# Optimization experiments

Measured on AMD Instinct MI355X. Metric: run time of the kernel, lower is better.

Reference implementation:

```python
import math
import jax, jax.numpy as jnp
from jax import lax

D_MODEL = 1024
BATCH = 8
SEQ = 4096
DEPTH = 2

HEAD_DIM = 64
ROPE_THETA = 500000.0
ROPE_FRAC = 4
QBLK = 128
EPS = 1e-6

DIFF_HEADS = 4
DIFF_DC = HEAD_DIM // 2
DIFF_DV = HEAD_DIM
MLSTM_HEADS = 4
MLSTM_DQK = HEAD_DIM
MLSTM_DV = HEAD_DIM
MLSTM_CHUNK = 64
CONV_W = 4
SB_HEADS = 4
SB_D = HEAD_DIM
DSA_HEADS = 4
DSA_D = HEAD_DIM
IDX_HEADS = 8
IDX_D = 32
DSA_TOPK_MAX = 256
N_BRANCH = 4
BRANCH_W = 4 * HEAD_DIM
D_FF = 2816

IN_COLS = (
    ("diff_q", DIFF_HEADS * 2 * DIFF_DC),
    ("diff_k", DIFF_HEADS * 2 * DIFF_DC),
    ("diff_v", DIFF_HEADS * DIFF_DV),
    ("ml_qk", 2 * MLSTM_HEADS * MLSTM_DQK),
    ("ml_v", MLSTM_HEADS * MLSTM_DV),
    ("ml_i", MLSTM_HEADS),
    ("ml_f", MLSTM_HEADS),
    ("ml_o", MLSTM_HEADS * MLSTM_DV),
    ("sb_q", SB_HEADS * SB_D),
    ("sb_k", SB_HEADS * SB_D),
    ("sb_v", SB_HEADS * SB_D),
    ("dsa_q", DSA_HEADS * DSA_D),
    ("dsa_k", DSA_D),
    ("dsa_v", DSA_D),
    ("idx_q", IDX_HEADS * IDX_D),
    ("idx_k", IDX_D),
    ("idx_w", IDX_HEADS),
    ("gates", N_BRANCH * D_MODEL),
)
N_IN = sum(w for _, w in IN_COLS)


def rmsnorm(x, g):
    xf = x.astype(jnp.float32)
    y = xf * lax.rsqrt(jnp.mean(xf * xf, axis=-1, keepdims=True) + EPS)
    return (y * g.astype(jnp.float32)).astype(x.dtype)


def rope(x, pos, rot_dim):
    half = rot_dim // 2
    inv = ROPE_THETA ** (-jnp.arange(half, dtype=jnp.float32) / half)
    ang = pos.astype(jnp.float32)[..., None] * inv
    ang = ang.reshape(ang.shape[:2] + (1,) * (x.ndim - 3) + (half,))
    cos, sin = jnp.cos(ang).astype(x.dtype), jnp.sin(ang).astype(x.dtype)
    x1, x2, rest = x[..., :half], x[..., half:rot_dim], x[..., rot_dim:]
    return jnp.concatenate([x1 * cos - x2 * sin, x1 * sin + x2 * cos, rest], axis=-1)


def split_cols(z):
    out, off = {}, 0
    for name, w in IN_COLS:
        out[name] = z[..., off:off + w]
        off += w
    return out


def causal_mask(q0, q1, strict):
    qpos = jnp.arange(q0, q1)[:, None]
    kpos = jnp.arange(q1)[None, :]
    return (kpos < qpos) if strict else (kpos <= qpos)


def sweep(block_fn, seq):
    return jnp.concatenate([block_fn(q0, q0 + QBLK) for q0 in range(0, seq, QBLK)], axis=1)


def swiglu(h, w_gu, w_down):
    g, u = jnp.split(h @ w_gu, 2, axis=-1)
    return (jax.nn.silu(g) * u) @ w_down


def causal_conv(x, w, b):
    y = lax.conv_general_dilated(x, w[:, None, :].astype(x.dtype), window_strides=(1,),
                                 padding=[(CONV_W - 1, 0)],
                                 dimension_numbers=("NWC", "WIO", "NWC"),
                                 feature_group_count=x.shape[-1])
    return y + b


def diff_attention(c, pos, qk_g, lam_p, head_g, layer_idx):
    B, S, _ = c["diff_q"].shape
    q = c["diff_q"].reshape(B, S, DIFF_HEADS, 2, DIFF_DC)
    k = c["diff_k"].reshape(B, S, DIFF_HEADS, 2, DIFF_DC)
    v = c["diff_v"].reshape(B, S, DIFF_HEADS, DIFF_DV)
    q = rope(rmsnorm(q, qk_g[0]), pos, DIFF_DC // ROPE_FRAC)
    k = rope(rmsnorm(k, qk_g[1]), pos, DIFF_DC // ROPE_FRAC)
    lam_init = 0.8 - 0.6 * math.exp(-0.3 * layer_idx)
    lp = lam_p.astype(jnp.float32)
    lam = jnp.exp(jnp.sum(lp[0] * lp[1])) - jnp.exp(jnp.sum(lp[2] * lp[3])) + lam_init
    scale = DIFF_DC ** -0.5

    def block(q0, q1):
        s = jnp.einsum("bqhcd,bkhcd->bhcqk", q[:, q0:q1], k[:, :q1]).astype(jnp.float32) * scale
        p = jax.nn.softmax(jnp.where(causal_mask(q0, q1, False), s, -jnp.inf), axis=-1)
        a = p[:, :, 0] - lam * p[:, :, 1]
        return jnp.einsum("bhqk,bkhd->bqhd", a.astype(v.dtype), v[:, :q1])

    o = rmsnorm(sweep(block, S), head_g) * (1.0 - lam_init)
    return o.reshape(B, S, DIFF_HEADS * DIFF_DV)


def mlstm_chunkwise(q, k, v, ig, lf):
    B, S, H, DK = q.shape
    DV = v.shape[-1]
    L = MLSTM_CHUNK
    NC = S // L

    def chunks(a):
        a = a.reshape((B, NC, L, H) + a.shape[3:])
        return jnp.moveaxis(a, (1, 3), (0, 2))

    tri = jnp.tril(jnp.ones((L, L), dtype=bool))

    def step(carry, inp):
        C, n, m = carry
        qb, kb, vb, ib, fb = inp
        b = jnp.cumsum(fb, axis=-1)
        dl = jnp.where(tri, b[..., :, None] - b[..., None, :] + ib[..., None, :], -jnp.inf)
        inter = b + m[..., None]
        mt = jnp.maximum(inter, jnp.max(dl, axis=-1))
        dw = jnp.exp(dl - mt[..., None])
        iw = jnp.exp(inter - mt)
        s = jnp.einsum("bhtd,bhsd->bhts", qb, kb) * dw
        num = iw[..., None] * jnp.einsum("bhtd,bhde->bhte", qb, C) + jnp.einsum("bhts,bhse->bhte", s, vb)
        den = iw * jnp.einsum("bhtd,bhd->bht", qb, n) + jnp.sum(s, axis=-1)
        h = num / jnp.maximum(jnp.abs(den), jnp.exp(-mt))[..., None]
        bl = b[..., -1]
        g = bl[..., None] - b + ib
        m_new = jnp.maximum(bl + m, jnp.max(g, axis=-1))
        decay = jnp.exp(bl + m - m_new)
        wk = jnp.exp(g - m_new[..., None])
        C = decay[..., None, None] * C + jnp.einsum("bhs,bhsd,bhse->bhde", wk, kb, vb)
        n = decay[..., None] * n + jnp.einsum("bhs,bhsd->bhd", wk, kb)
        return (C, n, m_new), h

    f32 = jnp.float32
    init = (jnp.zeros((B, H, DK, DV), f32), jnp.zeros((B, H, DK), f32), jnp.zeros((B, H), f32))
    _, hs = lax.scan(step, init, (chunks(q.astype(f32)), chunks(k.astype(f32)), chunks(v.astype(f32)),
                                  chunks(ig), chunks(lf)))
    return jnp.moveaxis(hs, (0, 2), (1, 3)).reshape(B, S, H, DV)


def mlstm(c, conv_w, conv_b, gate_b, head_g):
    B, S, _ = c["ml_v"].shape
    qk = jax.nn.silu(causal_conv(c["ml_qk"], conv_w, conv_b))
    q, k = jnp.split(qk, 2, axis=-1)
    q = q.reshape(B, S, MLSTM_HEADS, MLSTM_DQK) * (MLSTM_DQK ** -0.5)
    k = k.reshape(B, S, MLSTM_HEADS, MLSTM_DQK)
    v = c["ml_v"].reshape(B, S, MLSTM_HEADS, MLSTM_DV)
    gb = gate_b.astype(jnp.float32)
    ig = c["ml_i"].astype(jnp.float32) + gb[0]
    lf = jax.nn.log_sigmoid(c["ml_f"].astype(jnp.float32) + gb[1])
    h = mlstm_chunkwise(q, k, v, ig, lf).astype(c["ml_v"].dtype)
    o = jax.nn.sigmoid(c["ml_o"]).reshape(B, S, MLSTM_HEADS, MLSTM_DV)
    return (o * rmsnorm(h, head_g)).reshape(B, S, MLSTM_HEADS * MLSTM_DV)


def stick_breaking(c):
    B, S, _ = c["sb_q"].shape
    q = c["sb_q"].reshape(B, S, SB_HEADS, SB_D)
    k = c["sb_k"].reshape(B, S, SB_HEADS, SB_D)
    v = c["sb_v"].reshape(B, S, SB_HEADS, SB_D)
    scale = SB_D ** -0.5

    def block(q0, q1):
        z = jnp.einsum("bqhd,bkhd->bhqk", q[:, q0:q1], k[:, :q1]).astype(jnp.float32) * scale
        mask = causal_mask(q0, q1, True)
        log_1m = jnp.where(mask, jax.nn.log_sigmoid(-z), 0.0)
        after = lax.cumsum(log_1m, axis=3, reverse=True) - log_1m
        a = jnp.where(mask, jnp.exp(jax.nn.log_sigmoid(z) + after), 0.0)
        return jnp.einsum("bhqk,bkhd->bqhd", a.astype(v.dtype), v[:, :q1])

    return sweep(block, S).reshape(B, S, SB_HEADS * SB_D)


def dsa(c, pos, qk_g):
    B, S, _ = c["dsa_q"].shape
    q = rope(rmsnorm(c["dsa_q"].reshape(B, S, DSA_HEADS, DSA_D), qk_g[0]), pos, DSA_D // ROPE_FRAC)
    k = rope(rmsnorm(c["dsa_k"], qk_g[1]), pos, DSA_D // ROPE_FRAC)
    v = c["dsa_v"]
    qi = rope(c["idx_q"].reshape(B, S, IDX_HEADS, IDX_D), pos, IDX_D // ROPE_FRAC)
    ki = rope(c["idx_k"], pos, IDX_D // ROPE_FRAC)
    wi = c["idx_w"]
    topk = min(DSA_TOPK_MAX, S // 4)
    scale = DSA_D ** -0.5
    gather = jax.vmap(lambda a, i: a[i])

    def block(q0, q1):
        qpos = jnp.arange(q0, q1)
        r = jax.nn.relu(jnp.einsum("bqhd,bkd->bqhk", qi[:, q0:q1], ki[:, :q1]).astype(jnp.float32))
        score = jnp.einsum("bqh,bqhk->bqk", wi[:, q0:q1].astype(jnp.float32), r)
        score = jnp.where(jnp.arange(q1)[None, None, :] <= qpos[None, :, None], score, -jnp.inf)
        _, sel = lax.top_k(score, min(topk, q1))
        valid = sel <= qpos[None, :, None]
        ks, vs = gather(k, sel), gather(v, sel)
        s = jnp.einsum("bqhd,bqnd->bhqn", q[:, q0:q1], ks).astype(jnp.float32) * scale
        p = jax.nn.softmax(jnp.where(valid[:, None], s, -jnp.inf), axis=-1)
        return jnp.einsum("bhqn,bqnd->bqhd", p.astype(v.dtype), vs)

    return sweep(block, S).reshape(B, S, DSA_HEADS * DSA_D)


def setup_inputs(seed: int = 0) -> dict:
    key = jax.random.key(seed)
    ks = jax.random.split(key, 24)
    nrm = lambda k, shape, s: jax.random.normal(k, shape, jnp.float32) * s
    gain = lambda k, shape: 1.0 + 0.01 * jax.random.normal(k, shape, jnp.float32)
    ml_w = 2 * MLSTM_HEADS * MLSTM_DQK
    i_bias = nrm(ks[10], (DEPTH, MLSTM_HEADS), 0.1)
    f_bias = jnp.linspace(3.0, 6.0, MLSTM_HEADS)[None, :] + nrm(ks[11], (DEPTH, MLSTM_HEADS), 0.1)
    positions = (jnp.arange(SEQ, dtype=jnp.int32)[None, :]
                 + jax.random.randint(ks[1], (BATCH, 1), 0, 1024, dtype=jnp.int32))
    return {
        "x": nrm(ks[0], (BATCH, SEQ, D_MODEL), 1.0),
        "positions": positions,
        "ffn1_norm": gain(ks[2], (DEPTH, D_MODEL)),
        "ffn1_w_gu": nrm(ks[3], (DEPTH, D_MODEL, 2 * D_FF), D_MODEL ** -0.5),
        "ffn1_w_down": nrm(ks[4], (DEPTH, D_FF, D_MODEL), D_FF ** -0.5),
        "mix_norm": gain(ks[5], (DEPTH, D_MODEL)),
        "w_in": nrm(ks[6], (DEPTH, D_MODEL, N_IN), D_MODEL ** -0.5),
        "diff_qk_norm": gain(ks[7], (DEPTH, 2, DIFF_DC)),
        "diff_lambda": nrm(ks[8], (DEPTH, 4, DIFF_DC), 0.1),
        "diff_head_norm": gain(ks[9], (DEPTH, DIFF_DV)),
        "ml_conv_w": nrm(ks[12], (DEPTH, CONV_W, ml_w), CONV_W ** -0.5),
        "ml_conv_b": nrm(ks[13], (DEPTH, ml_w), 0.01),
        "ml_gate_bias": jnp.stack([i_bias, f_bias], axis=1),
        "ml_head_norm": gain(ks[14], (DEPTH, MLSTM_DV)),
        "dsa_qk_norm": gain(ks[15], (DEPTH, 2, DSA_D)),
        "w_branch": nrm(ks[16], (DEPTH, N_BRANCH, BRANCH_W, D_MODEL), BRANCH_W ** -0.5),
        "w_out": nrm(ks[17], (DEPTH, D_MODEL, D_MODEL), D_MODEL ** -0.5),
        "ffn2_norm": gain(ks[18], (DEPTH, D_MODEL)),
        "ffn2_w_gu": nrm(ks[19], (DEPTH, D_MODEL, 2 * D_FF), D_MODEL ** -0.5),
        "ffn2_w_down": nrm(ks[20], (DEPTH, D_FF, D_MODEL), D_FF ** -0.5),
    }


def reference(x, positions, ffn1_norm, ffn1_w_gu, ffn1_w_down, mix_norm, w_in, diff_qk_norm,
              diff_lambda, diff_head_norm, ml_conv_w, ml_conv_b, ml_gate_bias, ml_head_norm,
              dsa_qk_norm, w_branch, w_out, ffn2_norm, ffn2_w_gu, ffn2_w_down):
    B, S, _ = x.shape
    for l in range(DEPTH):
        x = x + 0.5 * swiglu(rmsnorm(x, ffn1_norm[l]), ffn1_w_gu[l], ffn1_w_down[l])
        h = rmsnorm(x, mix_norm[l])
        c = split_cols(h @ w_in[l])
# ... rest of the reference not shown
```

## Files before the change

### kernel.hip

```cpp
#include <hip/hip_runtime.h>
#include <hip/hip_cooperative_groups.h>
#include <cstdio>
#include <cstdint>
namespace cg = cooperative_groups;
#ifndef PROBE_DUP
#define PROBE_DUP 0
#endif
namespace pg8 {
#define PG8_LAS __attribute__((address_space(3)))
typedef unsigned short bf16_t;
typedef short bf16x8 __attribute__((ext_vector_type(8)));
typedef float f32x4 __attribute__((ext_vector_type(4)));
typedef unsigned u32x4 __attribute__((ext_vector_type(4)));
constexpr int BM = 256, BK = 64, HALF = 128, HTB = HALF * BK * 2  , STAGE_BYTES = 8 * HTB, NXCD = 8, WGM = 8;

__host__ __device__ __forceinline__ int lds_byte(int r, int c) { const int st = (r >> 4) * 2 + (c >> 5), rr = r & 15, cc = c & 31, ob = rr * 64 + cc * 2; return st * 1024 + (ob ^ (((ob >> 9) & 1) << 5)); }
__host__ __device__ __forceinline__ void stage_rc(int b, int& R, int& C) { const int st = b / 1024, sb = b % 1024, swz = sb ^ (((sb >> 9) & 1) << 5); R = (st >> 1) * 16 + swz / 64; C = (st & 1) * 32 + (swz % 64) / 2; }
__host__ __device__ __forceinline__ int perm32(int rho) { const int n = rho >> 4, i = rho & 15; return 8 * (i >> 2) + 4 * n + (i & 3); }

struct Unit { int pm, pn; };
struct Gemm { const bf16_t* A; const bf16_t* Bt; int M, N, K; };

struct StaticOrder {
    int nM, nN, nwg, G, c;
// ... 110 lines not shown
#pragma unroll
                for (int m = 0; m < 4; ++m)
#pragma unroll
                    for (int n = 0; n < 2; ++n) acc[a][b][m][n] = (f32x4){0.f, 0.f, 0.f, 0.f};
        cur = nxt; cA = nA; cB = nB; ++ui;
        if constexpr (ALIGN_EPI) { if (wr == 1) PG8_BAR; }
    }
    PG8_WAIT_V(0);
    if constexpr (!ALIGN_EPI) { if (wr == 0) PG8_BAR; }
    PG8_BAR;
    if constexpr (Epi::AFTER_DRAIN) { E.fused(acc, cur, wr, wc, fr, fq, lds, wid, lane); S.done(cur); }
#undef PG8_SA
#undef PG8_SB
#undef PG8_STAGE
#undef PG8_LDA
#undef PG8_LDB
#undef PG8_MMA
#undef PG8_WAIT_V
#undef PG8_WAIT_L
#undef PG8_BAR
#undef PG8_SCHED
}
}
#define LAS __attribute__((address_space(3)))
typedef unsigned short bf16;
typedef float f32x4 __attribute__((ext_vector_type(4)));
typedef float f32x16 __attribute__((ext_vector_type(16)));
typedef unsigned u32x4 __attribute__((ext_vector_type(4)));
typedef unsigned u32x2 __attribute__((ext_vector_type(2)));
typedef short s16x8 __attribute__((ext_vector_type(8)));

constexpr int NB = 8, SEQ = 4096, T = NB * SEQ, D = 1024, FF = 2816, DEPTH = 2, NIN = 7344, ZP = 3072, ZSP = 256;
constexpr int NTHR = 512, NWAVES = 8;
constexpr int LDS_BYTES = 147456;
constexpr float EPS = 1e-6f;

constexpr size_t MiB = (size_t)1 << 20;
constexpr size_t WS_CTL = 0;
constexpr size_t WS_W = 1 * MiB, WL_STRIDE = 52 * MiB;
constexpr size_t WL_GU1 = 0, WL_D1 = 11534336, WL_INA = 17301504, WL_G = 24117248, WL_BR = 32505856, WL_OUT = 34603008, WL_GU2 = 36700160, WL_D2 = 48234496;
constexpr size_t WS_HN = 106 * MiB, WS_BIG = 170 * MiB, WS_ZS = 362 * MiB, WS_O = 394 * MiB, WS_IK = 458 * MiB, WS_END = 460 * MiB;
constexpr size_t OB_STRIDE = (size_t)T * 256 * 2;

struct Params {
    const float* x; const int* pos;
    const float *ffn1_norm, *ffn1_gu, *ffn1_down, *mix_norm, *w_in, *diff_qk_norm, *diff_lambda, *diff_head_norm, *ml_conv_w, *ml_conv_b, *ml_gate_bias, *ml_head_norm,
        *dsa_qk_norm, *w_branch, *w_out, *ffn2_norm, *ffn2_gu, *ffn2_down;
    float* out; unsigned char* ws;
};

__device__ __forceinline__ unsigned f2bf(float f) { unsigned u = __float_as_uint(f); return (u + 0x7fffu + ((u >> 16) & 1u)) >> 16; }
__device__ __forceinline__ unsigned pk2(float lo, float hi) { unsigned r; asm("v_cvt_pk_bf16_f32 %0, %1, %2" : "=v"(r) : "v"(lo), "v"(hi)); return r; }
__device__ __forceinline__ float bflo(unsigned w) { return __uint_as_float(w << 16); }
__device__ __forceinline__ float bfhi(unsigned w) { return __uint_as_float(w & 0xffff0000u); }
__device__ __forceinline__ float wave_sum(float v) {
#pragma unroll
    for (int o = 1; o < 64; o <<= 1) v += __shfl_xor(v, o);
    return v;
}
__device__ __forceinline__ float wave_max(float v) {
#pragma unroll
    for (int o = 1; o < 64; o <<= 1) v = fmaxf(v, __shfl_xor(v, o));
    return v;
}
__device__ __forceinline__ int lane_fresh() { unsigned z = 0u; asm volatile("" : "+v"(z)); return (int)__builtin_amdgcn_mbcnt_hi(~0u, __builtin_amdgcn_mbcnt_lo(~0u, z)); }
__device__ __forceinline__ int tid_fresh(int wv) { int w = wv; asm volatile("" : "+s"(w)); return w * 64 + lane_fresh(); }
// ... 147 lines not shown
    pg8::gemm_phase<Epi, pg8::StaticOrder, true, true>((PG8_LAS unsigned char*)lds, g, S, E, wv);
}

__device__ __forceinline__ void tr_item(const float* W, int K, int srcN, int c0, int nv, bf16* WT, int r0, int k0, LAS float* scr, int lane, const float* gain) {
    const int c = lane & 31;
#pragma unroll 8
    for (int i = 0; i < 32; ++i) { const int kk = 2 * i + (lane >> 5); scr[kk * 33 + c] = (c < nv) ? W[(size_t)(k0 + kk) * srcN + c0 + c] * (gain ? gain[k0 + kk] : 1.f) : 0.f; }
    LDS_WAIT();
    const int c8 = lane & 7;
#pragma unroll
    for (int j = 0; j < 4; ++j) { const int n = (lane >> 3) + 8 * j; const LAS float* s = scr + (8 * c8) * 33 + n;
        u32x4 o; o.x = pk2(s[0 * 33], s[1 * 33]); o.y = pk2(s[2 * 33], s[3 * 33]); o.z = pk2(s[4 * 33], s[5 * 33]); o.w = pk2(s[6 * 33], s[7 * 33]);
        if (n < nv) *(u32x4*)(WT + (size_t)(r0 + n) * K + k0 + 8 * c8) = o; }
    LDS_WAIT();
}
struct SegRun { int base, gw, ngw, lane; LAS float* scr; };
__device__ __forceinline__ void run_seg(SegRun& R, const float* W, int K, int srcN, int c0, int ncols, bf16* WT, int r0, const float* gain = nullptr) {
    const int nblk = (ncols + 31) >> 5, nitems = (K >> 6) * nblk;
    int first = (R.gw - (R.base % R.ngw) + R.ngw) % R.ngw;
    for (int it = first; it < nitems; it += R.ngw) { const int kb = it / nblk, nb = it - kb * nblk; const int nv = min(32, ncols - nb * 32);
        tr_item(W, K, srcN, c0 + nb * 32, nv, WT, r0 + nb * 32, kb * 64, R.scr, R.lane, gain); }
    R.base += nitems;
}
__device__ __forceinline__ void convert_weights(const Params& p, int l, SegRun& R) {
    unsigned char* wl = p.ws + WS_W + (size_t)l * WL_STRIDE;
    for (int f = 0; f < 2; ++f) {
        const float* gu = (f ? p.ffn2_gu : p.ffn1_gu) + (size_t)l * D * 2 * FF; bf16* gut = (bf16*)(wl + (f ? WL_GU2 : WL_GU1));
        const float* gn = (f ? p.ffn2_norm : p.ffn1_norm) + l * D;
        for (int sg = 0; sg < 44; ++sg) run_seg(R, gu, D, 2 * FF, sg * 128, 128, gut, (sg % 22) * 256 + (sg / 22) * 128, gn);
        const float* dn = (f ? p.ffn2_down : p.ffn1_down) + (size_t)l * FF * D; bf16* dnt = (bf16*)(wl + (f ? WL_D2 : WL_D1));
        run_seg(R, dn, FF, D, 0, D, dnt, 0);
    }
    const float* wi = p.w_in + (size_t)l * D * NIN; bf16* ina = (bf16*)(wl + WL_INA);
    run_seg(R, wi, D, NIN, 0, 768, ina, 0, p.mix_norm + l * D);
    run_seg(R, wi, D, NIN, 768, 512, ina, 768, p.mix_norm + l * D);
    run_seg(R, wi, D, NIN, 1280, 256, ina, 1280, p.mix_norm + l * D);
    run_seg(R, wi, D, NIN, 1544, 256, ina, 1536, p.mix_norm + l * D);
    run_seg(R, wi, D, NIN, 1800, 768, ina, 1792, p.mix_norm + l * D);
    run_seg(R, wi, D, NIN, 2568, 256, ina, 2560, p.mix_norm + l * D);
    run_seg(R, wi, D, NIN, 2952, 256, ina, 2816, p.mix_norm + l * D);
    run_seg(R, wi, D, NIN, 2824, 128, ina, 3072, p.mix_norm + l * D);
    run_seg(R, wi, D, NIN, 3208, 40, ina, 3200, p.mix_norm + l * D);
    run_seg(R, wi, D, NIN, 1536, 8, ina, 3240, p.mix_norm + l * D);
    run_seg(R, wi, D, NIN, 3248, 4096, (bf16*)(wl + WL_G), 0, p.mix_norm + l * D);
    for (int b = 0; b < 4; ++b) run_seg(R, p.w_branch + ((size_t)l * 4 + b) * 256 * D, 256, D, 0, D, (bf16*)(wl + WL_BR) + (size_t)b * D * 256, 0);
    run_seg(R, p.w_out + (size_t)l * D * D, D, D, 0, D, (bf16*)(wl + WL_OUT), 0);
    for (int i = R.gw * 64 + R.lane; i < 80 * 128; i += R.ngw * 64) *((u32x4*)(ina + (size_t)3248 * D) + i) = (u32x4){0u, 0u, 0u, 0u};
}

__device__ __forceinline__ void xb_rows(const float* X, bf16* XB, u64_t* rs, int gw, int ngw, int lane) {
    for (int m = gw; m < T; m += ngw) {
        const f32x4* xr = (const f32x4*)(X + (size_t)m * D) + lane;
        f32x4 v[4]; float s = 0.f;
#pragma unroll
        for (int j = 0; j < 4; ++j) { v[j] = xr[64 * j]; s += (v[j].x * v[j].x + v[j].y * v[j].y) + (v[j].z * v[j].z + v[j].w * v[j].w); }
        s = wave_sum(s);
        unsigned long long* o8 = (unsigned long long*)(XB + (size_t)m * D) + lane;
#pragma unroll
        for (int j = 0; j < 4; ++j) o8[64 * j] = (unsigned long long)pk2(v[j].x, v[j].y) | ((unsigned long long)pk2(v[j].z, v[j].w) << 32);
        if (lane == 0) rs[m] = (u64_t)(s * 16777216.f);
    }
}

__device__ __forceinline__ void sincos_red(float ang, float& sn, float& cs) {
    const float n = rintf(ang * 0.15915494309189535f);
    float r = fmaf(-n, 6.28125f, ang); r = fmaf(-n, 0.0019353071795864769f, r);
    sn = __sinf(r); cs = __cosf(r);
}
template <int HALF>
__device__ __forceinline__ void rope4(float (&v)[4], int sl, float pos) {
    constexpr int LH = HALF / 4;
    float pv[4];
#pragma unroll
    for (int j = 0; j < 4; ++j) pv[j] = __shfl_xor(v[j], LH);
    if (sl < 2 * LH) {
        const bool first = sl < LH; const int i0 = (sl & (LH - 1)) * 4;
#pragma unroll
        for (int j = 0; j < 4; ++j) {
            constexpr float I4[4] = {1.0f, 0.03760603070259094f, 0.0014142135623842478f, 5.318296098266728e-05f};
            constexpr float I8[8] = {1.0f, 0.1939227432012558f, 0.03760603070259094f, 0.007292664609849453f, 0.0014142135623842478f, 0.00027424818836152554f, 5.318296098266728e-05f, 1.0313386155758053e-05f};
            const float inv = (HALF == 4) ? I4[j] : (i0 ? I8[4 + j] : I8[j]);
            float sn, cs; sincos_red(pos * inv, sn, cs);
            v[j] = first ? (v[j] * cs - pv[j] * sn) : (pv[j] * sn + v[j] * cs);
        }
    }
}
__device__ __forceinline__ void prep_phase(const Params& p, int l, int gw, int ngw, int lane) {
    bf16* Z = (bf16*)(p.ws + WS_BIG); float* ZS = (float*)(p.ws + WS_ZS); bf16* IK = (bf16*)(p.ws + WS_IK);
    const float* dg = p.diff_qk_norm + l * 64; const float* sg = p.dsa_qk_norm + l * 128;
    for (int tok = gw; tok < T; tok += ngw) {
        const float pos = (float)p.pos[tok];
#pragma unroll
        for (int which = 0; which < 2; ++which) {
            unsigned long long* ptr = (unsigned long long*)(Z + (size_t)tok * ZP + which * 256) + lane;
            const unsigned long long w = *ptr; float v[4] = {bflo((unsigned)w), bfhi((unsigned)w), bflo((unsigned)(w >> 32)), bfhi((unsigned)(w >> 32))};
            float ss = (v[0] * v[0] + v[1] * v[1]) + (v[2] * v[2] + v[3] * v[3]);
            ss += __shfl_xor(ss, 1); ss += __shfl_xor(ss, 2); ss += __shfl_xor(ss, 4);
            const float r = 1.f / sqrtf(ss * (1.f / 32.f) + EPS);
            const f32x4 g = *(const f32x4*)(dg + which * 32 + (lane & 7) * 4);
#pragma unroll
            for (int j = 0; j < 4; ++j) v[j] = v[j] * r * g[j];
            rope4<4>(v, lane & 7, pos);
            if (which == 0) {
#pragma unroll
                for (int j = 0; j < 4; ++j) v[j] *= 0.17677669529663687f;
            }
            *ptr = (unsigned long long)pk2(v[0], v[1]) | ((unsigned long long)pk2(v[2], v[3]) << 32);
        }
        {
            unsigned long long* ptr = (unsigned long long*)(Z + (size_t)tok * ZP + 2560) + lane;
            const unsigned long long w = *ptr; float v[4] = {bflo((unsigned)w), bfhi((unsigned)w), bflo((unsigned)(w >> 32)), bfhi((unsigned)(w >> 32))};
            float ss = (v[0] * v[0] + v[1] * v[1]) + (v[2] * v[2] + v[3] * v[3]);
            ss += __shfl_xor(ss, 1); ss += __shfl_xor(ss, 2); ss += __shfl_xor(ss, 4); ss += __shfl_xor(ss, 8);
            const float r = 1.f / sqrtf(ss * (1.f / 64.f) + EPS);
            const f32x4 g = *(const f32x4*)(sg + (lane & 15) * 4);
#pragma unroll
            for (int j = 0; j < 4; ++j) v[j] = v[j] * r * g[j];
            rope4<8>(v, lane & 15, pos);
#pragma unroll
            for (int j = 0; j < 4; ++j) v[j] *= 0.125f;
            *ptr = (unsigned long long)pk2(v[0], v[1]) | ((unsigned long long)pk2(v[2], v[3]) << 32);
        }
        {
            unsigned long long* ptr = (unsigned long long*)(Z + (size_t)tok * ZP + 2816) + lane;
            const unsigned long long w = *ptr; float v[4] = {bflo((unsigned)w), bfhi((unsigned)w), bflo((unsigned)(w >> 32)), bfhi((unsigned)(w >> 32))};
            rope4<4>(v, lane & 7, pos);
            *ptr = (unsigned long long)pk2(v[0], v[1]) | ((unsigned long long)pk2(v[2], v[3]) << 32);
// ... 179 lines not shown
            const LAS f32x4* vr = (const LAS f32x4*)(Vt + key * 64 + dvh * 32);
#pragma unroll
            for (int i = 0; i < 8; ++i) { const f32x4 vv = vr[i]; o[4 * i] = fmaf(pe, vv[0], o[4 * i]); o[4 * i + 1] = fmaf(pe, vv[1], o[4 * i + 1]); o[4 * i + 2] = fmaf(pe, vv[2], o[4 * i + 2]); o[4 * i + 3] = fmaf(pe, vv[3], o[4 * i + 3]); }
        }
    }
    const float inv = 1.f / lsum; float ss = 0.f;
#pragma unroll
    for (int i = 0; i < 32; ++i) { const float my = o[i] * inv; const float ot = __shfl_xor(my, 1); o[i] = (c == 0) ? (my - lam * ot) : (ot - lam * my); ss = fmaf(o[i], o[i], ss); }
    ss += __shfl_xor(ss, 2);
    const float rr = (1.f - lam_init) / sqrtf(ss * (1.f / 64.f) + EPS);
    if (c == 0) {
        const float* hg = p.diff_head_norm + l * 64 + dvh * 32; u32x4* dst = (u32x4*)(O0 + tok * 256 + h * 64 + dvh * 32);
#pragma unroll
        for (int i = 0; i < 4; ++i) { u32x4 w; w.x = pk2(o[8 * i] * rr * hg[8 * i], o[8 * i + 1] * rr * hg[8 * i + 1]); w.y = pk2(o[8 * i + 2] * rr * hg[8 * i + 2], o[8 * i + 3] * rr * hg[8 * i + 3]);
            w.z = pk2(o[8 * i + 4] * rr * hg[8 * i + 4], o[8 * i + 5] * rr * hg[8 * i + 5]); w.w = pk2(o[8 * i + 6] * rr * hg[8 * i + 6], o[8 * i + 7] * rr * hg[8 * i + 7]); dst[i] = w; }
    }
    __syncthreads();
}

__device__ __forceinline__ unsigned pkbf(float lo, float hi) { unsigned r; asm("v_cvt_pk_bf16_f32 %0, %1, %2" : "=v"(r) : "v"(lo), "v"(hi)); return r; }
__device__ __forceinline__ void diffm_item(const Params& p, int l, int bh, int qb, LAS unsigned char* lds, int wv) {
    const int tid = tid_fresh(wv), lane = tid & 63, half = lane >> 5, r32 = lane & 31, b = bh >> 2, h = bh & 3;
    const bf16* Z = (const bf16*)(p.ws + WS_BIG); bf16* O0 = (bf16*)(p.ws + WS_O);
    LAS bf16* Ks = (LAS bf16*)lds; LAS bf16* Vt = Ks + 64 * 72;
    const float* lp = p.diff_lambda + l * 128; float s01 = 0.f, s23 = 0.f, gqm = 0.f, gkm = 0.f;
#pragma unroll 2
    for (int i = 0; i < 32; ++i) { s01 = fmaf(lp[i], lp[32 + i], s01); s23 = fmaf(lp[64 + i], lp[96 + i], s23);
        gqm = fmaxf(gqm, fabsf(p.diff_qk_norm[l * 64 + i])); gkm = fmaxf(gkm, fabsf(p.diff_qk_norm[l * 64 + 32 + i])); }
    const float lam_init = 0.8f - 0.6f * __expf(-0.3f * (float)l); const float lam = __expf(s01) - __expf(s23) + lam_init;
    const float coff = 5.65685424949238f * gqm * gkm;
    const int qw = qb * 256 + 32 * wv;
    const size_t tokb = (size_t)b * SEQ;
    s16x8 qf[2][2];
    { const bf16* qp = Z + (tokb + qw + r32) * ZP + h * 64 + half * 8;
#pragma unroll
      for (int c = 0; c < 2; ++c)
#pragma unroll
          for (int s = 0; s < 2; ++s) qf[c][s] = *(const s16x8*)(qp + c * 32 + 16 * s); }
    f32x16 oacc[2][2];
#pragma unroll
    for (int c = 0; c < 2; ++c)
#pragma unroll
        for (int db = 0; db < 2; ++db)
#pragma unroll
            for (int r = 0; r < 16; ++r) oacc[c][db][r] = 0.f;
    float ls0 = 0.f, ls1 = 0.f;
    const int nt = (qb + 1) * 4;
    const int kkey = tid >> 3, kch = tid & 7, vkey = tid & 63, vdc = tid >> 6;
    const bf16* kgp = Z + (tokb + kkey) * ZP + 256 + h * 64 + kch * 8;
    const bf16* vgp = Z + (tokb + vkey) * ZP + 512 + h * 64 + vdc * 8;
    u32x4 kreg = *(const u32x4*)kgp, vreg = *(const u32x4*)vgp;
#pragma unroll 1
    for (int t = 0; t < nt; ++t) {
        __syncthreads();
        *(LAS u32x4*)(Ks + kkey * 72 + kch * 8) = kreg;
        { LAS bf16* vd = Vt + (vdc * 8) * 72 + vkey;
          vd[0] = (bf16)(vreg.x & 0xffffu); vd[72] = (bf16)(vreg.x >> 16); vd[144] = (bf16)(vreg.y & 0xffffu); vd[216] = (bf16)(vreg.y >> 16);
          vd[288] = (bf16)(vreg.z & 0xffffu); vd[360] = (bf16)(vreg.z >> 16); vd[432] = (bf16)(vreg.w & 0xffffu); vd[504] = (bf16)(vreg.w >> 16); }
        __syncthreads();
        if (t + 1 < nt) { kreg = *(const u32x4*)(kgp + (size_t)(t + 1) * 64 * ZP); vreg = *(const u32x4*)(vgp + (size_t)(t + 1) * 64 * ZP); }
        const int k0 = t * 64;
#pragma unroll
        for (int sub = 0; sub < 2; ++sub) {
            const int kb = k0 + 32 * sub;
            if (kb <= qw + 31) {
                f32x16 s0, s1;
#pragma unroll
                for (int r = 0; r < 16; ++r) { s0[r] = 0.f; s1[r] = 0.f; }
                const LAS bf16* kr = Ks + (32 * sub + r32) * 72 + 8 * half;
#pragma unroll
                for (int s = 0; s < 2; ++s) {
                    const s16x8 a0 = *(const LAS s16x8*)(kr + 16 * s), a1 = *(const LAS s16x8*)(kr + 32 + 16 * s);
                    s0 = __builtin_amdgcn_mfma_f32_32x32x16_bf16(a0, qf[0][s], s0, 0, 0, 0);
                    s1 = __builtin_amdgcn_mfma_f32_32x32x16_bf16(a1, qf[1][s], s1, 0, 0, 0);
                }
                const bool diag = (kb + 31 > qw);
#pragma unroll
                for (int r = 0; r < 16; ++r) {
                    float p0 = __expf(s0[r] - coff), p1 = __expf(s1[r] - coff);
                    if (diag) { const int key = kb + 8 * (r >> 2) + 4 * half + (r & 3); if (key > qw + r32) { p0 = 0.f; p1 = 0.f; } }
                    ls0 += p0; ls1 += p1; s0[r] = p0; s1[r] = p1;
                }
// ... 6 lines not shown
#pragma unroll
                    for (int db = 0; db < 2; ++db) {
                        const LAS bf16* vr = Vt + (db * 32 + r32) * 72 + 32 * sub + 16 * s + 4 * half;
                        const u32x2 v0 = *(const LAS u32x2*)vr, v1 = *(const LAS u32x2*)(vr + 8);
                        const u32x4 vv = (u32x4){v0.x, v0.y, v1.x, v1.y};
                        const s16x8 vf = __builtin_bit_cast(s16x8, vv);
                        oacc[0][db] = __builtin_amdgcn_mfma_f32_32x32x16_bf16(vf, pf0, oacc[0][db], 0, 0, 0);
                        oacc[1][db] = __builtin_amdgcn_mfma_f32_32x32x16_bf16(vf, pf1, oacc[1][db], 0, 0, 0);
                    }
                }
            }
        }
    }
    ls0 += __shfl_xor(ls0, 32); ls1 += __shfl_xor(ls1, 32);
    const float i0 = 1.f / ls0, i1 = lam / ls1;
    float ss = 0.f;
#pragma unroll
    for (int db = 0; db < 2; ++db)
#pragma unroll
        for (int r = 0; r < 16; ++r) { const float v = oacc[0][db][r] * i0 - oacc[1][db][r] * i1; oacc[0][db][r] = v; ss = fmaf(v, v, ss); }
    ss += __shfl_xor(ss, 32);
    const float rr = (1.f - lam_init) / sqrtf(ss * (1.f / 64.f) + EPS);
    const float* hg = p.diff_head_norm + l * 64;
    bf16* orow = O0 + (tokb + qw + r32) * 256 + h * 64;
#pragma unroll
    for (int db = 0; db < 2; ++db)
#pragma unroll
        for (int g = 0; g < 4; ++g) { const int d0 = db * 32 + 8 * g + 4 * half; const f32x4 gg = *(const f32x4*)(hg + d0);
            u32x2 w; w.x = pkbf(oacc[0][db][4 * g] * rr * gg[0], oacc[0][db][4 * g + 1] * rr * gg[1]); w.y = pkbf(oacc[0][db][4 * g + 2] * rr * gg[2], oacc[0][db][4 * g + 3] * rr * gg[3]);
            *(u32x2*)(orow + d0) = w; }
    __syncthreads();
}

__device__ __forceinline__ void sb_item(const Params& p, int bh, int g, LAS unsigned char* lds, int wv) {
    const int tid = tid_fresh(wv), lane = tid & 63, w = tid >> 6, b = bh >> 2, h = bh & 3;
    const bf16* Z = (const bf16*)(p.ws + WS_BIG); bf16* O2 = (bf16*)(p.ws + WS_O + 2 * OB_STRIDE);
    LAS float* KV = (LAS float*)lds + w * 4096;
    const int t0 = g * 512 + w * 64, t = t0 + lane; const size_t tok = (size_t)b * SEQ + t;
    float q[64], o[64];
    { const u32x4* qp = (const u32x4*)(Z + tok * ZP + 1792 + h * 64);
#pragma unroll
      for (int i = 0; i < 8; ++i) { const u32x4 x = qp[i]; q[8 * i] = bflo(x.x); q[8 * i + 1] = bfhi(x.x); q[8 * i + 2] = bflo(x.y); q[8 * i + 3] = bfhi(x.y); q[8 * i + 4] = bflo(x.z); q[8 * i + 5] = bfhi(x.z); q[8 * i + 6] = bflo(x.w); q[8 * i + 7] = bfhi(x.w); } }
#pragma unroll
    for (int i = 0; i < 64; ++i) o[i] = 0.f;
    float R = 0.f;
    const int lkey = lane >> 1, lhalf = lane & 1;
    for (int slo = t0 + 32; slo >= 0; slo -= 32) {
        asm volatile("s_waitcnt lgkmcnt(0)" ::: "memory");
        { const size_t ktok = (size_t)b * SEQ + slo + lkey;
          const u32x4* ks = (const u32x4*)(Z + ktok * ZP + 2048 + h * 64 + lhalf * 32); const u32x4* vs = (const u32x4*)(Z + ktok * ZP + 2304 + h * 64 + lhalf * 32);
          LAS float* kd = KV + lkey * 128 + lhalf * 32; LAS float* vd = kd + 64;
#pragma unroll
          for (int i = 0; i < 4; ++i) { const u32x4 x = ks[i]; *(LAS f32x4*)(kd + 8 * i) = (f32x4){bflo(x.x), bfhi(x.x), bflo(x.y), bfhi(x.y)}; *(LAS f32x4*)(kd + 8 * i + 4) = (f32x4){bflo(x.z), bfhi(x.z), bflo(x.w), bfhi(x.w)}; }
#pragma unroll
          for (int i = 0; i < 4; ++i) { const u32x4 x = vs[i]; *(LAS f32x4*)(vd + 8 * i) = (f32x4){bflo(x.x), bfhi(x.x), bflo(x.y), bfhi(x.y)}; *(LAS f32x4*)(vd + 8 * i + 4) = (f32x4){bflo(x.z), bfhi(x.z), bflo(x.w), bfhi(x.w)}; } }
        asm volatile("s_waitcnt lgkmcnt(0)" ::: "memory");
        for (int kk = 31; kk >= 0; --kk) {
            const int s = slo + kk; const bool act = s < t;
            const LAS f32x4* kr = (const LAS f32x4*)(KV + kk * 128);
            float z = 0.f;
#pragma unroll
            for (int i = 0; i < 16; ++i) { const f32x4 kv = kr[i]; z = fmaf(q[4 * i], kv[0], z); z = fmaf(q[4 * i + 1], kv[1], z); z = fmaf(q[4 * i + 2], kv[2], z); z = fmaf(q[4 * i + 3], kv[3], z); }
            z *= 0.125f;
            const float lb = fminf(z, 0.f) - __logf(1.f + __expf(-fabsf(z)));
            const float a = act ? __expf(lb + R) : 0.f;
            R += act ? (lb - z) : 0.f;
#pragma unroll
            for (int i = 0; i < 16; ++i) { const f32x4 vv = kr[16 + i]; o[4 * i] = fmaf(a, vv[0], o[4 * i]); o[4 * i + 1] = fmaf(a, vv[1], o[4 * i + 1]); o[4 * i + 2] = fmaf(a, vv[2], o[4 * i + 2]); o[4 * i + 3] = fmaf(a, vv[3], o[4 * i + 3]); }
        }
        if (__all(R < -104.f)) break;
    }
    u32x4* dst = (u32x4*)(O2 + tok * 256 + h * 64);
#pragma unroll
    for (int i = 0; i < 8; ++i) { u32x4 x; x.x = pk2(o[8 * i], o[8 * i + 1]); x.y = pk2(o[8 * i + 2], o[8 * i + 3]); x.z = pk2(o[8 * i + 4], o[8 * i + 5]); x.w = pk2(o[8 * i + 6], o[8 * i + 7]); dst[i] = x; }
    asm volatile("s_waitcnt lgkmcnt(0)" ::: "memory");
}
constexpr size_t WS_MLS = 460 * MiB, WS_DEC = WS_MLS + 5 * 32 * 4096 * 4, WS_UN = 463 * MiB, WS_NV = WS_UN + 512 * 1024, WS_UT = 464 * MiB, WS_CT = 496 * MiB, WS_END2 = 512 * MiB;
constexpr int MLN = 32 * 4096;
__device__ __forceinline__ void ml_prepass(const Params& p, int l, int bh, int lane) {
    const int b = bh >> 2, h = bh & 3; const float* ZS = (const float*)(p.ws + WS_ZS);
    float* MLS = (float*)(p.ws + WS_MLS); float* DEC = (float*)(p.ws + WS_DEC);
    const float gb_i = p.ml_gate_bias[(l * 2 + 0) * 4 + h], gb_f = p.ml_gate_bias[(l * 2 + 1) * 4 + h];
    float cA = 0.f, cB = 0.f;
#pragma unroll 1
    for (int c4 = 0; c4 < 16; ++c4) {
        float igv[4], fzv[4];
#pragma unroll
        for (int k = 0; k < 4; ++k) { const size_t tok = (size_t)b * SEQ + (c4 * 4 + k) * 64 + lane; igv[k] = ZS[tok * ZSP + 168 + h]; fzv[k] = ZS[tok * ZSP + 172 + h]; }
#pragma unroll
        for (int k = 0; k < 4; ++k) {
            const int c = c4 * 4 + k;
            const float ig = igv[k] + gb_i, fz = fzv[k] + gb_f;
            const float lf = fminf(fz, 0.f) - __logf(1.f + __expf(-fabsf(fz)));
            float bsum = lf;
#pragma unroll
            for (int d = 1; d < 64; d <<= 1) { const float n = __shfl_up(bsum, d); if (lane >= d) bsum += n; }
            const float bl = __shfl(bsum, 63);
            const float a = ig - bsum;
            float pm = a;
#pragma unroll
            for (int d = 1; d < 64; d <<= 1) { const float n = __shfl_up(pm, d); if (lane >= d) pm = fmaxf(pm, n); }
            const float gmax = bl + __shfl(pm, 63);
            const int ti = bh * 4096 + c * 64 + lane;
            MLS[ti] = bsum; MLS[MLN + ti] = a; MLS[2 * MLN + ti] = pm;
            cA = (lane == c) ? bl : cA; cB = (lane == c) ? gmax : cB;
        }
    }
    float sA = cA, sB = cB;
// ... 463 lines not shown
                    const float x2 = (oacc[db][4 * g + 2] + xch[(db * 16 + 4 * g + 2) * 64 + lane]) * is, x3 = (oacc[db][4 * g + 3] + xch[(db * 16 + 4 * g + 3) * 64 + lane]) * is;
                    u32x2 wo; wo.x = pkbf(x0, x1); wo.y = pkbf(x2, x3); *(u32x2*)(orow + d0) = wo; }
        }
    }
#undef DSA_SCORES
    __syncthreads();
}

constexpr int Q_ML = 32, Q_DIFF = 512, Q_DSA = 1024, Q_SB = 256, Q_TOTAL = Q_ML + Q_DIFF + Q_DSA + Q_SB;
__device__ __forceinline__ int next_item(unsigned* ctr, LAS int* slot, int wv) {
    __syncthreads();
    if (tid_fresh(wv) == 0) *slot = (int)atomicAdd(ctr, 1u);
    __syncthreads();
    return *slot;
}
__device__ __forceinline__ void mixer_phase1(int l, LAS unsigned char* lds, int wv, int co = 0) {
    LAS int* slot = (LAS int*)(lds + LDS_BYTES - 64);
    { const Params p = load_params(); unsigned* ctr = (unsigned*)(p.ws + WS_CTL) + 64 * (4 * l + 0 + co);
      for (;;) { const int it = next_item(ctr, slot, wv); if (it >= Q_DIFF) break; diffm_item(p, l, it & 31, 15 - (it >> 5), lds, wv); } }
    { const Params p = load_params(); unsigned* ctr = (unsigned*)(p.ws + WS_CTL) + 64 * (4 * l + 1 + co);
      for (;;) { const int it = next_item(ctr, slot, wv); if (it >= 512) break; mlB_item(p, l, it & 31, it >> 5, lds, wv); } }
}
__device__ __forceinline__ void mixer_phase2(int l, LAS unsigned char* lds, int wv, int co = 0) {
    LAS int* slot = (LAS int*)(lds + LDS_BYTES - 64);
    { const Params p = load_params(); unsigned* ctr = (unsigned*)(p.ws + WS_CTL) + 64 * (4 * l + 2 + co);
      for (;;) { const int it = next_item(ctr, slot, wv); if (it >= 32 + Q_DSA) break;
          if (it < 32) mlS_item(p, it, wv); else { const int i = it - 32; dsa_item(p, l, i & 7, 127 - (i >> 3), lds, wv); } } }
}
__device__ __forceinline__ void mixer_phase3(int l, LAS unsigned char* lds, int wv, int co = 0) {
    LAS int* slot = (LAS int*)(lds + LDS_BYTES - 64);
    { const Params p = load_params(); unsigned* ctr = (unsigned*)(p.ws + WS_CTL) + 64 * (4 * l + 3 + co);
      for (;;) { const int it = next_item(ctr, slot, wv); if (it >= 512) break; mlD_item(p, l, it & 31, it >> 5, lds, wv); } }
    { const Params p = load_params(); unsigned* ctr = (unsigned*)(p.ws + WS_CTL) + 64 * (8 + l + co);
      for (;;) { const int it = next_item(ctr, slot, wv); if (it >= Q_SB) break; sb_item(p, it >> 3, it & 7, lds, wv); } }
}

#define XB_TMO      128
#define XB_XCNT(j)  (256  + 64 * (j))
#define XB_XSUB(j)  (1280 + 64 * (j))
#define XB_XGEN(j)  (2304 + 64 * (j))
#define XB_TOP      3328
#define XB_TOPGEN   3392
#define XCD_BAR_WORDS 3456
#define XB_SPIN_CAP (1u << 20)
constexpr int CW_BAR = 8192;
__device__ __forceinline__ unsigned xb_ld(unsigned* p)              { return __hip_atomic_load(p, __ATOMIC_RELAXED, __HIP_MEMORY_SCOPE_AGENT); }
__device__ __forceinline__ unsigned xb_add(unsigned* p, unsigned v) { return __hip_atomic_fetch_add(p, v, __ATOMIC_RELAXED, __HIP_MEMORY_SCOPE_AGENT); }
__device__ __forceinline__ unsigned xb_xcc_id() { return (unsigned)__builtin_amdgcn_s_getreg((3 << 11) | 20) & 0xFu; }
#define XB_SPIN(cond, bar) do { unsigned _sp = 0; while (cond) { __builtin_amdgcn_s_sleep(1); \
    if ((++_sp & 255u) == 0u) { if (xb_ld(&(bar)[XB_TMO])) break; if (_sp > XB_SPIN_CAP) { atomicAdd(&(bar)[XB_TMO], 1u); break; } } } } while (0)
__device__ __forceinline__ void xcd_post(int wv) {
    const Params p = load_params(); unsigned* bar = (unsigned*)(p.ws + WS_CTL) + CW_BAR;
    if (tid_fresh(wv) == 0) (void)xb_add(&bar[XB_XCNT(xb_xcc_id())], 1u);
}
__device__ __forceinline__ void xcd_barrier_complete(unsigned* bar, unsigned x, unsigned& nloc, unsigned& nx) {
    const unsigned G = gridDim.x * gridDim.y * gridDim.z;
    unsigned sum, cnt, mine, sp = 0u;
    for (;;) {
        sum = 0u; cnt = 0u; mine = 0u;
#pragma unroll
        for (unsigned j = 0; j < 16; ++j) { const unsigned c = xb_ld(&bar[XB_XCNT(j)]); sum += c; cnt += (c > 0u) ? 1u : 0u; mine = (j == x) ? c : mine; }
        if (sum == G) break;
        __builtin_amdgcn_s_sleep(1);
        if ((++sp & 255u) == 0u) { if (xb_ld(&bar[XB_TMO])) break; if (sp > XB_SPIN_CAP) { atomicAdd(&bar[XB_TMO], 1u); break; } }
    }
    nloc = mine > 0u ? mine : 1u; nx = cnt > 0u ? cnt : 1u;
}
// ... 123 lines not shown
```

Before: 6.971 ms.

## Read stick-breaking K/V via scalar loads from per-layer permuted projection columns

Stick-breaking attention stops staging K/V tiles through LDS as fp32 and instead has each wave read one key/value row per step with scalar dwordx16 loads, converting bf16 on the fly. To make the SB K and V columns adjacent (K at offset 0, V at offset +0x200), the w_in column layout is permuted per layer, and the diff-attention Q/K offsets and prep phase follow the new column map. This removes LDS traffic and barriers from the SB loop, but it serialises one scalar-load round trip per key and checks the early-exit test less often.

```diff
diff --git a/kernel.hip b/kernel.hip
--- a/kernel.hip
+++ b/kernel.hip
@@ -166,6 +166,9 @@
 
 constexpr int NB = 8, SEQ = 4096, T = NB * SEQ, D = 1024, FF = 2816, DEPTH = 2, NIN = 7344, ZP = 3072, ZSP = 256;
 constexpr int NTHR = 512, NWAVES = 8;
+__host__ __device__ constexpr int col_dq(int l) { return l ? 2048 : 0; }
+__host__ __device__ constexpr int col_dk(int l) { return l ? 2304 : 256; }
+__host__ __device__ constexpr int col_sbk(int l) { return l ? 0 : 2048; }
 constexpr int LDS_BYTES = 147456;
 constexpr float EPS = 1e-6f;
 
@@ -379,11 +382,15 @@
         run_seg(R, dn, FF, D, 0, D, dnt, 0);
     }
     const float* wi = p.w_in + (size_t)l * D * NIN; bf16* ina = (bf16*)(wl + WL_INA);
-    run_seg(R, wi, D, NIN, 0, 768, ina, 0, p.mix_norm + l * D);
+    run_seg(R, wi, D, NIN, 0, 256, ina, col_dq(l), p.mix_norm + l * D);
+    run_seg(R, wi, D, NIN, 256, 256, ina, col_dk(l), p.mix_norm + l * D);
+    run_seg(R, wi, D, NIN, 512, 256, ina, 512, p.mix_norm + l * D);
     run_seg(R, wi, D, NIN, 768, 512, ina, 768, p.mix_norm + l * D);
     run_seg(R, wi, D, NIN, 1280, 256, ina, 1280, p.mix_norm + l * D);
     run_seg(R, wi, D, NIN, 1544, 256, ina, 1536, p.mix_norm + l * D);
-    run_seg(R, wi, D, NIN, 1800, 768, ina, 1792, p.mix_norm + l * D);
+    run_seg(R, wi, D, NIN, 1800, 256, ina, 1792, p.mix_norm + l * D);
+    run_seg(R, wi, D, NIN, 2056, 256, ina, col_sbk(l), p.mix_norm + l * D);
+    run_seg(R, wi, D, NIN, 2312, 256, ina, col_sbk(l) + 256, p.mix_norm + l * D);
     run_seg(R, wi, D, NIN, 2568, 256, ina, 2560, p.mix_norm + l * D);
     run_seg(R, wi, D, NIN, 2952, 256, ina, 2816, p.mix_norm + l * D);
     run_seg(R, wi, D, NIN, 2824, 128, ina, 3072, p.mix_norm + l * D);
@@ -439,7 +446,7 @@
         const float pos = (float)p.pos[tok];
 #pragma unroll
         for (int which = 0; which < 2; ++which) {
-            unsigned long long* ptr = (unsigned long long*)(Z + (size_t)tok * ZP + which * 256) + lane;
+            unsigned long long* ptr = (unsigned long long*)(Z + (size_t)tok * ZP + (which ? col_dk(l) : col_dq(l))) + lane;
             const unsigned long long w = *ptr; float v[4] = {bflo((unsigned)w), bfhi((unsigned)w), bflo((unsigned)(w >> 32)), bfhi((unsigned)(w >> 32))};
             float ss = (v[0] * v[0] + v[1] * v[1]) + (v[2] * v[2] + v[3] * v[3]);
             ss += __shfl_xor(ss, 1); ss += __shfl_xor(ss, 2); ss += __shfl_xor(ss, 4);
@@ -685,7 +692,7 @@
     const int qw = qb * 256 + 32 * wv;
     const size_t tokb = (size_t)b * SEQ;
     s16x8 qf[2][2];
-    { const bf16* qp = Z + (tokb + qw + r32) * ZP + h * 64 + half * 8;
+    { const bf16* qp = Z + (tokb + qw + r32) * ZP + col_dq(l) + h * 64 + half * 8;
 #pragma unroll
       for (int c = 0; c < 2; ++c)
 #pragma unroll
@@ -700,7 +707,7 @@
     float ls0 = 0.f, ls1 = 0.f;
     const int nt = (qb + 1) * 4;
     const int kkey = tid >> 3, kch = tid & 7, vkey = tid & 63, vdc = tid >> 6;
-    const bf16* kgp = Z + (tokb + kkey) * ZP + 256 + h * 64 + kch * 8;
+    const bf16* kgp = Z + (tokb + kkey) * ZP + col_dk(l) + h * 64 + kch * 8;
     const bf16* vgp = Z + (tokb + vkey) * ZP + 512 + h * 64 + vdc * 8;
     u32x4 kreg = *(const u32x4*)kgp, vreg = *(const u32x4*)vgp;
 #pragma unroll 1
@@ -773,10 +780,10 @@
     __syncthreads();
 }
 
-__device__ __forceinline__ void sb_item(const Params& p, int bh, int g, LAS unsigned char* lds, int wv) {
-    const int tid = tid_fresh(wv), lane = tid & 63, w = tid >> 6, b = bh >> 2, h = bh & 3;
+typedef unsigned u32x16 __attribute__((ext_vector_type(16)));
+__device__ __forceinline__ void sb_item(const Params& p, int l, int bh, int g, LAS unsigned char* lds, int wv) {
+    const int tid = tid_fresh(wv), lane = tid & 63, w = wv, b = bh >> 2, h = bh & 3; (void)lds;
     const bf16* Z = (const bf16*)(p.ws + WS_BIG); bf16* O2 = (bf16*)(p.ws + WS_O + 2 * OB_STRIDE);
-    LAS float* KV = (LAS float*)lds + w * 4096;
     const int t0 = g * 512 + w * 64, t = t0 + lane; const size_t tok = (size_t)b * SEQ + t;
     float q[64], o[64];
     { const u32x4* qp = (const u32x4*)(Z + tok * ZP + 1792 + h * 64);
@@ -785,36 +792,32 @@
 #pragma unroll
     for (int i = 0; i < 64; ++i) o[i] = 0.f;
     float R = 0.f;
-    const int lkey = lane >> 1, lhalf = lane & 1;
-    for (int slo = t0 + 32; slo >= 0; slo -= 32) {
-        asm volatile("s_waitcnt lgkmcnt(0)" ::: "memory");
-        { const size_t ktok = (size_t)b * SEQ + slo + lkey;
-          const u32x4* ks = (const u32x4*)(Z + ktok * ZP + 2048 + h * 64 + lhalf * 32); const u32x4* vs = (const u32x4*)(Z + ktok * ZP + 2304 + h * 64 + lhalf * 32);
-          LAS float* kd = KV + lkey * 128 + lhalf * 32; LAS float* vd = kd + 64;
-#pragma unroll
-          for (int i = 0; i < 4; ++i) { const u32x4 x = ks[i]; *(LAS f32x4*)(kd + 8 * i) = (f32x4){bflo(x.x), bfhi(x.x), bflo(x.y), bfhi(x.y)}; *(LAS f32x4*)(kd + 8 * i + 4) = (f32x4){bflo(x.z), bfhi(x.z), bflo(x.w), bfhi(x.w)}; }
-#pragma unroll
-          for (int i = 0; i < 4; ++i) { const u32x4 x = vs[i]; *(LAS f32x4*)(vd + 8 * i) = (f32x4){bflo(x.x), bfhi(x.x), bflo(x.y), bfhi(x.y)}; *(LAS f32x4*)(vd + 8 * i + 4) = (f32x4){bflo(x.z), bfhi(x.z), bflo(x.w), bfhi(x.w)}; } }
-        asm volatile("s_waitcnt lgkmcnt(0)" ::: "memory");
-        for (int kk = 31; kk >= 0; --kk) {
-            const int s = slo + kk; const bool act = s < t;
-            const LAS f32x4* kr = (const LAS f32x4*)(KV + kk * 128);
-            float z = 0.f;
-#pragma unroll
-            for (int i = 0; i < 16; ++i) { const f32x4 kv = kr[i]; z = fmaf(q[4 * i], kv[0], z); z = fmaf(q[4 * i + 1], kv[1], z); z = fmaf(q[4 * i + 2], kv[2], z); z = fmaf(q[4 * i + 3], kv[3], z); }
-            z *= 0.125f;
-            const float lb = fminf(z, 0.f) - __logf(1.f + __expf(-fabsf(z)));
-            const float a = act ? __expf(lb + R) : 0.f;
-            R += act ? (lb - z) : 0.f;
-#pragma unroll
-            for (int i = 0; i < 16; ++i) { const f32x4 vv = kr[16 + i]; o[4 * i] = fmaf(a, vv[0], o[4 * i]); o[4 * i + 1] = fmaf(a, vv[1], o[4 * i + 1]); o[4 * i + 2] = fmaf(a, vv[2], o[4 * i + 2]); o[4 * i + 3] = fmaf(a, vv[3], o[4 * i + 3]); }
-        }
-        if (__all(R < -104.f)) break;
+    const bf16* kbase = Z + (size_t)b * SEQ * ZP + col_sbk(l) + h * 64;
+#pragma unroll 1
+    for (int s = t0 + 62; s >= 0; --s) {
+        const bf16* kp = kbase + (size_t)s * ZP;
+        u32x16 k0, k1, v0, v1;
+        asm volatile("s_load_dwordx16 %0, %4, 0x0\n\ts_load_dwordx16 %1, %4, 0x40\n\ts_load_dwordx16 %2, %4, 0x200\n\ts_load_dwordx16 %3, %4, 0x240\n\ts_waitcnt lgkmcnt(0)"
+                     : "=s"(k0), "=s"(k1), "=s"(v0), "=s"(v1) : "s"(kp) : "memory");
+        const bool act = s < t;
+        float z = 0.f;
+#pragma unroll
+        for (int i = 0; i < 16; ++i) { z = fmaf(q[2 * i], bflo(k0[i]), z); z = fmaf(q[2 * i + 1], bfhi(k0[i]), z); }
+#pragma unroll
+        for (int i = 0; i < 16; ++i) { z = fmaf(q[32 + 2 * i], bflo(k1[i]), z); z = fmaf(q[33 + 2 * i], bfhi(k1[i]), z); }
+        z *= 0.125f;
+        const float lb = fminf(z, 0.f) - __logf(1.f + __expf(-fabsf(z)));
+        const float a = act ? __expf(lb + R) : 0.f;
+        R += act ? (lb - z) : 0.f;
+#pragma unroll
+        for (int i = 0; i < 16; ++i) { o[2 * i] = fmaf(a, bflo(v0[i]), o[2 * i]); o[2 * i + 1] = fmaf(a, bfhi(v0[i]), o[2 * i + 1]); }
+#pragma unroll
+        for (int i = 0; i < 16; ++i) { o[32 + 2 * i] = fmaf(a, bflo(v1[i]), o[32 + 2 * i]); o[33 + 2 * i] = fmaf(a, bfhi(v1[i]), o[33 + 2 * i]); }
+        if ((s & 31) == 0) { if (__all(R < -104.f)) break; }
     }
     u32x4* dst = (u32x4*)(O2 + tok * 256 + h * 64);
 #pragma unroll
     for (int i = 0; i < 8; ++i) { u32x4 x; x.x = pk2(o[8 * i], o[8 * i + 1]); x.y = pk2(o[8 * i + 2], o[8 * i + 3]); x.z = pk2(o[8 * i + 4], o[8 * i + 5]); x.w = pk2(o[8 * i + 6], o[8 * i + 7]); dst[i] = x; }
-    asm volatile("s_waitcnt lgkmcnt(0)" ::: "memory");
 }
 constexpr size_t WS_MLS = 460 * MiB, WS_DEC = WS_MLS + 5 * 32 * 4096 * 4, WS_UN = 463 * MiB, WS_NV = WS_UN + 512 * 1024, WS_UT = 464 * MiB, WS_CT = 496 * MiB, WS_END2 = 512 * MiB;
 constexpr int MLN = 32 * 4096;
@@ -1344,7 +1347,7 @@
     { const Params p = load_params(); unsigned* ctr = (unsigned*)(p.ws + WS_CTL) + 64 * (4 * l + 3 + co);
       for (;;) { const int it = next_item(ctr, slot, wv); if (it >= 512) break; mlD_item(p, l, it & 31, it >> 5, lds, wv); } }
     { const Params p = load_params(); unsigned* ctr = (unsigned*)(p.ws + WS_CTL) + 64 * (8 + l + co);
-      for (;;) { const int it = next_item(ctr, slot, wv); if (it >= Q_SB) break; sb_item(p, it >> 3, it & 7, lds, wv); } }
+      for (;;) { const int it = next_item(ctr, slot, wv); if (it >= Q_SB) break; sb_item(p, l, it >> 3, it & 7, lds, wv); } }
 }
 
 #define XB_TMO      128
```

New measurement: 6.760 ms. -3.0%, faster.
